# Optimization experiments

Measured on AMD Instinct MI355X. Metric: run time of the kernel, lower is better.

## Reference

```python
"""One layer of a hybrid bidirectional encoder trunk applied to two request batches
with the same parameter arrays.

Layer (pre-norm, plain residuals):
  xn = RMSNorm(x)
  [q|k|v|u|Bg|Cg|gate_logits] = xn @ w_in                (one combined projection)
  a  = 2-D neighbourhood attention(q, k, v) over the token grid (8 heads x 64)
  c  = Bg * conv3_depthwise(Cg * u)                        (short gated conv, 512 ch)
  g_a, g_c = sigmoid(gate_logits + b_gate)                 (per-channel, D_MODEL wide)
  x  = x + (g_a * (a @ w_attn_branch) + g_c * (c @ w_conv_branch)) @ w_out
  x  = x + SwiGLU(RMSNorm(x))
y = RMSNorm_final(x)

Inputs : x_prompt (BATCH, SEQ, D_MODEL), x_sample (DEC_BATCH, DEC_SEQ, D_MODEL), weights.
Outputs: (y_prompt (BATCH, SEQ, D_MODEL), y_sample (DEC_BATCH, DEC_SEQ, D_MODEL)).
"""
import jax, jax.numpy as jnp
from jax import lax
import numpy as np

D_MODEL = 1024
BATCH = 8
SEQ = 8192
DEPTH = 1
DEC_BATCH = 2
DEC_SEQ = 8192

GRID_W = 64
N_HEADS = 8
HEAD_DIM = 64
D_ATTN = N_HEADS * HEAD_DIM
D_CONV = 512
CONV_W = 3
WIN_ROWS_MAX = 8
WIN_COLS = 16
COL_BLOCK = 16
KEY_COL_BLOCK = COL_BLOCK + WIN_COLS
N_COL_BLOCKS = GRID_W // COL_BLOCK
N_BRANCHES = 2
D_IN_PROJ = 3 * D_ATTN + 3 * D_CONV + N_BRANCHES * D_MODEL
D_FF = ((8 * D_MODEL + 3 * 256 - 1) // (3 * 256)) * 256
RMS_EPS = 1e-6
NEG_INF = -1e30


def rms_norm(x, g):
    xf = x.astype(jnp.float32)
    y = xf * lax.rsqrt(jnp.mean(xf * xf, axis=-1, keepdims=True) + RMS_EPS)
    return (y * g.astype(jnp.float32)).astype(x.dtype)


def neighbourhood_attention(q, k, v, rpb):
    """q, k, v: (B, L, D_ATTN); rpb: (N_HEADS, 2*WIN_ROWS_MAX-1, 2*WIN_COLS-1).
    Each query attends to the clamped min(8, ROWS) x 16 window of grid neighbours.
    Keys/values are gathered per query grid row: the row band via dynamic_slice,
    then a 32-column key block per 16-column query block, masked to the exact window."""
    bsz, seq_len, _ = q.shape
    rows = seq_len // GRID_W
    wr = min(WIN_ROWS_MAX, rows)
    qg = q.reshape(bsz, rows, N_COL_BLOCKS, COL_BLOCK, N_HEADS, HEAD_DIM)
    kg = k.reshape(bsz, rows, GRID_W, N_HEADS, HEAD_DIM)
    vg = v.reshape(bsz, rows, GRID_W, N_HEADS, HEAD_DIM)

    j = np.arange(N_COL_BLOCKS)
    kcol = np.clip(j * COL_BLOCK - WIN_COLS // 2, 0, GRID_W - KEY_COL_BLOCK)[:, None] + np.arange(KEY_COL_BLOCK)[None, :]
    qcol = j[:, None] * COL_BLOCK + np.arange(COL_BLOCK)[None, :]
    cstart = np.clip(qcol - WIN_COLS // 2, 0, GRID_W - WIN_COLS)
    valid = (kcol[:, None, :] >= cstart[:, :, None]) & (kcol[:, None, :] < cstart[:, :, None] + WIN_COLS)
    col_idx = np.clip(kcol[:, None, :] - qcol[:, :, None] + WIN_COLS - 1, 0, 2 * WIN_COLS - 2)
    valid = jnp.asarray(valid)
    rpb_cols = rpb[:, :, col_idx]
    scale = HEAD_DIM ** -0.5

    def row_step(r):
        rs = jnp.clip(r - wr // 2, 0, rows - wr)
        qb = lax.dynamic_index_in_dim(qg, r, axis=1, keepdims=False)
        kr = lax.dynamic_slice_in_dim(kg, rs, wr, axis=1)
        vr = lax.dynamic_slice_in_dim(vg, rs, wr, axis=1)
        kb = kr[:, :, kcol]
        vb = vr[:, :, kcol]
        s = jnp.einsum('bjqhd,bwjkhd->bhjqwk', qb, kb).astype(jnp.float32) * scale
        ri = rs + jnp.arange(wr) - r + (WIN_ROWS_MAX - 1)
        bias = jnp.take(rpb_cols, ri, axis=1).transpose(0, 2, 3, 1, 4)
        s = s + bias[None].astype(jnp.float32)
        s = jnp.where(valid[None, None, :, :, None, :], s, NEG_INF)
        sh = s.shape
        p = jax.nn.softmax(s.reshape(sh[:4] + (wr * KEY_COL_BLOCK,)), axis=-1).reshape(sh)
        return jnp.einsum('bhjqwk,bwjkhd->bjqhd', p.astype(v.dtype), vb)

    out = lax.map(row_step, jnp.arange(rows))
    return out.transpose(1, 0, 2, 3, 4, 5).reshape(bsz, seq_len, D_ATTN)


def short_conv(z, w):
    """Centred depthwise width-3 convolution over positions. z: (B, L, C), w: (3, C)."""
    zp = jnp.pad(z, ((0, 0), (1, 1), (0, 0)))
    return zp[:, :-2] * w[0] + zp[:, 1:-1] * w[1] + zp[:, 2:] * w[2]


def mixer(xn, w_in, b_gate, rpb, conv_w, w_attn_branch, w_conv_branch, w_out):
    proj = jnp.einsum('bld,de->ble', xn, w_in)
    splits = np.cumsum([D_ATTN, D_ATTN, D_ATTN, D_CONV, D_CONV, D_CONV])
    q, k, v, u, bg, cg, gl = jnp.split(proj, splits, axis=-1)
    a = neighbourhood_attention(q, k, v, rpb)
    c = bg * short_conv(cg * u, conv_w)
    gates = jax.nn.sigmoid(gl + b_gate)
    g_a, g_c = jnp.split(gates, 2, axis=-1)
    merged = g_a * jnp.einsum('ble,ed->bld', a, w_attn_branch) + g_c * jnp.einsum('ble,ed->bld', c, w_conv_branch)
    return jnp.einsum('bld,de->ble', merged, w_out)


def swiglu(xn, w_ffn_in, w_ffn_down):
    h = jnp.einsum('bld,df->blf', xn, w_ffn_in)
    gate, up = jnp.split(h, 2, axis=-1)
    return jnp.einsum('blf,fd->bld', jax.nn.silu(gate) * up, w_ffn_down)


def trunk(x, norm_mix_g, w_in, b_gate, rpb, conv_w, w_attn_branch, w_conv_branch, w_out,
          norm_ffn_g, w_ffn_in, w_ffn_down, norm_final_g):
    for i in range(DEPTH):
        x = x + mixer(rms_norm(x, norm_mix_g[i]), w_in[i], b_gate[i], rpb[i], conv_w[i],
                      w_attn_branch[i], w_conv_branch[i], w_out[i])
        x = x + swiglu(rms_norm(x, norm_ffn_g[i]), w_ffn_in[i], w_ffn_down[i])
    return rms_norm(x, norm_final_g)


def setup_inputs(seed: int = 0) -> dict:
    key = jax.random.key(seed)
    ks = jax.random.split(key, 16)
    f32 = jnp.float32
    n = lambda k, shape, s: jax.random.normal(k, shape, f32) * s
    return {
        "x_prompt": n(ks[0], (BATCH, SEQ, D_MODEL), 1.0),
        "x_sample": n(ks[1], (DEC_BATCH, DEC_SEQ, D_MODEL), 1.0),
        "norm_mix_g": 1.0 + n(ks[2], (DEPTH, D_MODEL), 0.02),
        "w_in": n(ks[3], (DEPTH, D_MODEL, D_IN_PROJ), D_MODEL ** -0.5),
        "b_gate": n(ks[4], (DEPTH, N_BRANCHES * D_MODEL), 0.02),
        "rpb": n(ks[5], (DEPTH, N_HEADS, 2 * WIN_ROWS_MAX - 1, 2 * WIN_COLS - 1), 0.5),
        "conv_w": n(ks[6], (DEPTH, CONV_W, D_CONV), CONV_W ** -0.5),
        "w_attn_branch": n(ks[7], (DEPTH, D_ATTN, D_MODEL), D_ATTN ** -0.5),
        "w_conv_branch": n(ks[8], (DEPTH, D_CONV, D_MODEL), D_CONV ** -0.5),
        "w_out": n(ks[9], (DEPTH, D_MODEL, D_MODEL), D_MODEL ** -0.5),
        "norm_ffn_g": 1.0 + n(ks[10], (DEPTH, D_MODEL), 0.02),
        "w_ffn_in": n(ks[11], (DEPTH, D_MODEL, 2 * D_FF), D_MODEL ** -0.5),
        "w_ffn_down": n(ks[12], (DEPTH, D_FF, D_MODEL), D_FF ** -0.5),
        "norm_final_g": 1.0 + n(ks[13], (D_MODEL,), 0.02),
    }


def reference(x_prompt, x_sample, norm_mix_g, w_in, b_gate, rpb, conv_w, w_attn_branch,
              w_conv_branch, w_out, norm_ffn_g, w_ffn_in, w_ffn_down, norm_final_g):
    y_prompt = trunk(x_prompt, norm_mix_g, w_in, b_gate, rpb, conv_w, w_attn_branch, w_conv_branch,
                     w_out, norm_ffn_g, w_ffn_in, w_ffn_down, norm_final_g)
    y_sample = trunk(x_sample, norm_mix_g, w_in, b_gate, rpb, conv_w, w_attn_branch, w_conv_branch,
                     w_out, norm_ffn_g, w_ffn_in, w_ffn_down, norm_final_g)
    return (y_prompt, y_sample)
```

## Files before the change

kernel.hip:

```cpp
#include <hip/hip_runtime.h>
#include <hip/hip_cooperative_groups.h>
#include <cstdio>
#include <cstdint>
namespace cg = cooperative_groups;

#define DI __device__ __forceinline__
#define LAS __attribute__((address_space(3)))
typedef unsigned short bf16_t;
typedef short bf16x8 __attribute__((ext_vector_type(8)));
typedef short s16x4 __attribute__((ext_vector_type(4)));
typedef float f32x4 __attribute__((ext_vector_type(4)));
typedef float f32x2 __attribute__((ext_vector_type(2)));
typedef unsigned u32x4 __attribute__((ext_vector_type(4)));
typedef unsigned u32x2 __attribute__((ext_vector_type(2)));
typedef __bf16 bf16x2n __attribute__((ext_vector_type(2)));

constexpr int M = 81920, MP = 65536, D = 1024, DA = 512, DFF = 2816, SEQ = 8192;
constexpr int NIN = 5120, NMAIN = 4608;
constexpr float RMS_EPS = 1e-6f, LOG2E = 1.4426950408889634f;
constexpr float QSCALE = 0.125f * LOG2E;
constexpr size_t MiB = 1u << 20;
constexpr size_t WS_WIN = 1 * MiB, WS_WA = 11 * MiB, WS_WC = 12 * MiB, WS_WOUT = 13 * MiB, WS_WFI = 15 * MiB, WS_WFD = 26 * MiB;
constexpr size_t WS_RSQ1 = 32 * MiB, WS_RSQ2 = 38 * MiB;
constexpr size_t WS_G = 44 * MiB, WS_Q = 364 * MiB, WS_K = 444 * MiB, WS_VT = 524 * MiB, WS_UBC = 604 * MiB, WS_XN = 844 * MiB;
constexpr size_t WS_AC = WS_XN, WS_MG = WS_Q, WS_X1B = WS_VT, WS_ACT = WS_G, WS_END = 1004 * MiB;
constexpr int LDS_BYTES = 135168;

DI unsigned pk2(float lo, float hi) { f32x2 v = {lo, hi}; return __builtin_bit_cast(unsigned, __builtin_convertvector(v, bf16x2n)); }
DI float bf_lo(unsigned w) { return __uint_as_float(w << 16); }
DI float bf_hi(unsigned w) { return __uint_as_float(w & 0xffff0000u); }
DI float fast_sigmoid(float v) { return __builtin_amdgcn_rcpf(1.0f + __builtin_amdgcn_exp2f(-v * LOG2E)); }

namespace pg8 {
constexpr int BM = 256, BK = 64, HALF = 128, HTB = HALF * BK * 2, STAGE_BYTES = 8 * HTB, NXCD = 8, WGM = 8;
DI int lds_byte(int r, int c) { const int st = (r >> 4) * 2 + (c >> 5), rr = r & 15, cc = c & 31, ob = rr * 64 + cc * 2; return st * 1024 + (ob ^ (((ob >> 9) & 1) << 5)); }
DI void stage_rc(int b, int& R, int& C) { const int st = b / 1024, sb = b % 1024, swz = sb ^ (((sb >> 9) & 1) << 5); R = (st >> 1) * 16 + swz / 64; C = (st & 1) * 32 + (swz % 64) / 2; }
DI int perm32(int rho) { const int n = rho >> 4, i = rho & 15; return 8 * (i >> 2) + 4 * n + (i & 3); }

struct Unit { int pm, pn; };
struct Gemm { const bf16_t* A; const bf16_t* Bt; int M, N, K, lda; };

struct StaticOrder {
    int nM, nN, nwg, G, c;
    DI void init(int M_, int N_, int G_, int c_) { nM = M_ / BM; nN = N_ / BM; nwg = nM * nN; G = G_; c = c_; }
    DI bool next(int i, Unit& u) const {
        const long L = (long)i * G + c; if (L >= nwg) return false;
        int wgid = (int)L; { const int q = nwg / NXCD, r = nwg % NXCD, xcd = wgid % NXCD, off = wgid / NXCD; wgid = (xcd < r ? xcd * (q + 1) : r * (q + 1) + (xcd - r) * q) + off; }
        const int nig = WGM * nN, gid = wgid / nig, fm = gid * WGM, gsz = (nM - fm) < WGM ? (nM - fm) : WGM;
        u.pm = fm + ((wgid % nig) % gsz); u.pn = (wgid % nig) / gsz; return true;
    }
};

template <class Epi, class Sched, bool ALIGN_EPI>
DI void gemm_phase(LAS unsigned char* lds, const Gemm g, const Sched& S, const Epi& E) {
    const int tid = threadIdx.x, wid = __builtin_amdgcn_readfirstlane(tid >> 6), lane = tid & 63, wr = wid >> 2, wc = wid & 3, fr = lane & 15, fq = lane >> 4;
    const int K = g.K, nt = K / BK, lda = g.lda;
    unsigned voffA[2], voffB[2];
#pragma unroll
    for (int i = 0; i < 2; ++i) { int R, C; stage_rc(tid * 16 + i * 8192, R, C); const int Rb = Epi::PERM ? ((R & ~31) + perm32(R & 31)) : R;
        voffA[i] = (unsigned)(R * lda + C) * 2u; voffB[i] = (unsigned)(Rb * K + C) * 2u; }
    const size_t kstep = (size_t)(BK * 2);
    const size_t hstepA = (size_t)HALF * lda * 2, hstepB = (size_t)HALF * K * 2;
    const size_t tstepA = 2 * hstepA, tstepB = 2 * hstepB;
    const unsigned ldsw = (unsigned)wid * 1024u;
    const int aoff = lds_byte(wr * 64 + fr, fq * 8), boff = lds_byte(wc * 32 + fr, fq * 8);
#define PG8_SA(b, h) (((b) * 2 + (h)) * HTB)
#define PG8_SB(b, h) ((4 + (b) * 2 + (h)) * HTB)
#define PG8_STAGE(bufoff, gbase, voff) do { _Pragma("unroll") for (int _i = 0; _i < 2; ++_i) \
        __builtin_amdgcn_global_load_lds((const unsigned*)((const char*)(gbase) + (voff)[_i]), (LAS unsigned*)(lds + (bufoff) + ldsw + _i * 8192), 16, 0, 0); } while (0)
#define PG8_LDA(dst, b, h) do { _Pragma("unroll") for (int m = 0; m < 4; ++m) _Pragma("unroll") for (int k = 0; k < 2; ++k) dst[m][k] = *(const LAS bf16x8*)(lds + PG8_SA(b, h) + aoff + m * 2048 + k * 1024); } while (0)
#define PG8_LDB(dst, b, h) do { _Pragma("unroll") for (int n = 0; n < 2; ++n) _Pragma("unroll") for (int k = 0; k < 2; ++k) dst[n][k] = *(const LAS bf16x8*)(lds + PG8_SB(b, h) + boff + n * 2048 + k * 1024); } while (0)
#define PG8_MMA(ai, bj, At, Bt) do { __builtin_amdgcn_s_setprio(1); _Pragma("unroll") for (int m = 0; m < 4; ++m) _Pragma("unroll") for (int n = 0; n < 2; ++n) _Pragma("unroll") for (int k = 0; k < 2; ++k) \
        acc[ai][bj][m][n] = __builtin_amdgcn_mfma_f32_16x16x32_bf16(Bt[n][k], At[m][k], acc[ai][bj][m][n], 0, 0, 0); __builtin_amdgcn_s_setprio(0); } while (0)
#define PG8_WAIT_V(n) asm volatile("s_waitcnt vmcnt(" #n ")" ::: "memory")
#define PG8_WAIT_L(n) asm volatile("s_waitcnt lgkmcnt(" #n ")" ::: "memory")
#define PG8_BAR __builtin_amdgcn_s_barrier()
#define PG8_SCHED __builtin_amdgcn_sched_barrier(0)
    Unit cur, nxt; int ui = 0;
    if (!S.next(0, cur)) return;
    f32x4 acc[2][2][4][2];
#pragma unroll
    for (int a = 0; a < 2; ++a)
#pragma unroll
        for (int b = 0; b < 2; ++b)
#pragma unroll
            for (int m = 0; m < 4; ++m)
#pragma unroll
                for (int n = 0; n < 2; ++n) acc[a][b][m][n] = (f32x4){0.f, 0.f, 0.f, 0.f};
    bf16x8 At[4][2], B0[2][2], B1[2][2];
    const char* cA = (const char*)g.A + (size_t)cur.pm * tstepA; const char* cB = (const char*)g.Bt + (size_t)cur.pn * tstepB;
    PG8_STAGE(PG8_SB(0, 0), cB, voffB); PG8_STAGE(PG8_SB(0, 1), cB + hstepB, voffB); PG8_STAGE(PG8_SA(0, 0), cA, voffA); PG8_STAGE(PG8_SA(0, 1), cA + hstepA, voffA);
    if (wr == 1) PG8_BAR;
    PG8_WAIT_V(2); PG8_BAR;
    PG8_STAGE(PG8_SB(1, 0), cB + kstep, voffB); PG8_STAGE(PG8_SA(1, 0), cA + kstep, voffA); PG8_STAGE(PG8_SB(1, 1), cB + hstepB + kstep, voffB);
    PG8_WAIT_V(6); PG8_BAR;
    for (;;) {
        const bool has_next = S.next(ui + 1, nxt);
        const char* nA = has_next ? (const char*)g.A + (size_t)nxt.pm * tstepA : cA; const char* nB = has_next ? (const char*)g.Bt + (size_t)nxt.pn * tstepB : cB;
        for (int t = 0; t < nt; t += 2) {
            const bool last = (t == nt - 2);
            const char* a1 = cA + (size_t)(t + 1) * kstep;
            const char* a2 = last ? nA : cA + (size_t)(t + 2) * kstep; const char* b2 = last ? nB : cB + (size_t)(t + 2) * kstep;
            const char* a3 = a2 + kstep; const char* b3 = b2 + kstep;
            PG8_LDB(B0, 0, 0); PG8_LDB(B1, 0, 1); PG8_SCHED; PG8_LDA(At, 0, 0); PG8_STAGE(PG8_SA(1, 1), a1 + hstepA, voffA);
            PG8_WAIT_V(8); PG8_WAIT_L(0); PG8_BAR; PG8_MMA(0, 0, At, B0); PG8_MMA(0, 1, At, B1); PG8_BAR; PG8_SCHED;
            PG8_LDA(At, 0, 1); PG8_STAGE(PG8_SB(0, 0), b2, voffB); PG8_STAGE(PG8_SB(0, 1), b2 + hstepB, voffB); PG8_STAGE(PG8_SA(0, 0), a2, voffA);
            PG8_WAIT_V(8); PG8_WAIT_L(0); PG8_BAR; PG8_MMA(1, 0, At, B0); PG8_MMA(1, 1, At, B1); PG8_BAR; PG8_SCHED;
            PG8_LDB(B0, 1, 0); PG8_LDB(B1, 1, 1); PG8_SCHED; PG8_LDA(At, 1, 0); PG8_STAGE(PG8_SA(0, 1), a2 + hstepA, voffA);
            PG8_WAIT_V(8); PG8_WAIT_L(0); PG8_BAR; PG8_MMA(0, 0, At, B0); PG8_MMA(0, 1, At, B1); PG8_BAR; PG8_SCHED;
            PG8_LDA(At, 1, 1); PG8_STAGE(PG8_SB(1, 0), b3, voffB); PG8_STAGE(PG8_SB(1, 1), b3 + hstepB, voffB); PG8_STAGE(PG8_SA(1, 0), a3, voffA);
            PG8_WAIT_V(8); PG8_WAIT_L(0); PG8_BAR; PG8_MMA(1, 0, At, B0); PG8_MMA(1, 1, At, B1); PG8_BAR; PG8_SCHED;
        }
        if constexpr (ALIGN_EPI) { if (wr == 0) PG8_BAR; }
        E(acc, cur, wr, wc, fr, fq);
        if (!has_next) break;
#pragma unroll
        for (int a = 0; a < 2; ++a)
#pragma unroll
            for (int b = 0; b < 2; ++b)
#pragma unroll
                for (int m = 0; m < 4; ++m)
#pragma unroll
                    for (int n = 0; n < 2; ++n) acc[a][b][m][n] = (f32x4){0.f, 0.f, 0.f, 0.f};
        cur = nxt; cA = nA; cB = nB; ++ui;
        if constexpr (ALIGN_EPI) { if (wr == 1) PG8_BAR; }
    }
    PG8_WAIT_V(0);
    if constexpr (!ALIGN_EPI) { if (wr == 0) PG8_BAR; }
    PG8_BAR;
#undef PG8_SA
#undef PG8_SB
#undef PG8_STAGE
#undef PG8_LDA
#undef PG8_LDB
#undef PG8_MMA
#undef PG8_WAIT_V
#undef PG8_WAIT_L
#undef PG8_BAR
#undef PG8_SCHED
}
}
using pg8::Unit;

struct EpiProj {
    static constexpr bool PERM = true;
    bf16_t *Q, *K, *UBC, *G; const float* bgate;
    DI void operator()(const f32x4 (&acc)[2][2][4][2], const Unit& u, int wr, int wc, int fr, int fq) const {
        const int row0 = u.pm * 256 + wr * 64 + fr, cl = wc * 32 + 8 * fq, pn = u.pn;
        bf16_t* base; int ld; float sc = 1.f; bool gate = false; int gcol = 0;
        if (pn < 2) { base = Q + pn * 256; ld = 512; sc = QSCALE; }
        else if (pn < 4) { base = K + (pn - 2) * 256; ld = 512; }
        else if (pn < 10) { base = UBC + (pn - 4) * 256; ld = 1536; }
        else { base = G + (pn - 10) * 256; ld = 2048; gate = true; gcol = (pn - 10) * 256; }
        f32x4 bv[2][2];
#pragma unroll
        for (int bj = 0; bj < 2; ++bj)
#pragma unroll
            for (int n = 0; n < 2; ++n) bv[bj][n] = gate ? *(const f32x4*)(bgate + gcol + cl + bj * 128 + 4 * n) : (f32x4){0.f, 0.f, 0.f, 0.f};
#pragma unroll
        for (int ai = 0; ai < 2; ++ai)
#pragma unroll
            for (int m = 0; m < 4; ++m) { bf16_t* rowp = base + (size_t)(row0 + ai * 128 + m * 16) * ld + cl;
#pragma unroll
                for (int bj = 0; bj < 2; ++bj) { f32x4 v0 = acc[ai][bj][m][0] + bv[bj][0], v1 = acc[ai][bj][m][1] + bv[bj][1];
                    if (gate) {
#pragma unroll
                        for (int e = 0; e < 4; ++e) { v0[e] = fast_sigmoid(v0[e]); v1[e] = fast_sigmoid(v1[e]); }
                    } else { v0 = v0 * sc; v1 = v1 * sc; }
                    u32x4 w; w.x = pk2(v0[0], v0[1]); w.y = pk2(v0[2], v0[3]); w.z = pk2(v1[0], v1[1]); w.w = pk2(v1[2], v1[3]);
                    *(u32x4*)(rowp + bj * 128) = w; } }
    }
};
struct EpiVT {
    static constexpr bool PERM = true;
    bf16_t* VT;
    DI void operator()(const f32x4 (&acc)[2][2][4][2], const Unit& u, int wr, int wc, int fr, int fq) const {
        const int ch0 = u.pm * 256 + wr * 64 + fr, tokl = u.pn * 256 + wc * 32 + 8 * fq;
#pragma unroll
        for (int ai = 0; ai < 2; ++ai)
#pragma unroll
            for (int m = 0; m < 4; ++m) { const int ch = ch0 + ai * 128 + m * 16, h = ch >> 6, d = ch & 63;
#pragma unroll
                for (int bj = 0; bj < 2; ++bj) { const int tok = tokl + bj * 128, b = tok >> 13, t = tok & 8191, row = t >> 6, col = t & 63;
                    const f32x4 v0 = acc[ai][bj][m][0], v1 = acc[ai][bj][m][1];
                    u32x4 w; w.x = pk2(v0[0], v0[1]); w.y = pk2(v0[2], v0[3]); w.z = pk2(v1[0], v1[1]); w.w = pk2(v1[2], v1[3]);
                    *(u32x4*)(VT + ((((size_t)(b * 8 + h) * 128 + row) * 64 + d) * 64 + col)) = w; } }
    }
};
struct EpiBranch {
    static constexpr bool PERM = true;
    bf16_t* MG; const bf16_t* G; int second;
    DI void operator()(const f32x4 (&acc)[2][2][4][2], const Unit& u, int wr, int wc, int fr, int fq) const {
        const int row0 = u.pm * 256 + wr * 64 + fr, c0 = u.pn * 256 + wc * 32 + 8 * fq;
#pragma unroll
        for (int ai = 0; ai < 2; ++ai)
#pragma unroll
            for (int m = 0; m < 4; ++m) { const size_t row = (size_t)(row0 + ai * 128 + m * 16);
#pragma unroll
                for (int bj = 0; bj < 2; ++bj) { const int c = c0 + bj * 128;
                    const u32x4 gw = *(const u32x4*)(G + row * 2048 + second * 1024 + c);
                    f32x4 v0 = acc[ai][bj][m][0], v1 = acc[ai][bj][m][1];
                    v0[0] *= bf_lo(gw.x); v0[1] *= bf_hi(gw.x); v0[2] *= bf_lo(gw.y); v0[3] *= bf_hi(gw.y);
                    v1[0] *= bf_lo(gw.z); v1[1] *= bf_hi(gw.z); v1[2] *= bf_lo(gw.w); v1[3] *= bf_hi(gw.w);
                    u32x4* dst = (u32x4*)(MG + row * 1024 + c);
                    if (second) { const u32x4 o = *dst;
                        v0[0] += bf_lo(o.x); v0[1] += bf_hi(o.x); v0[2] += bf_lo(o.y); v0[3] += bf_hi(o.y);
                        v1[0] += bf_lo(o.z); v1[1] += bf_hi(o.z); v1[2] += bf_lo(o.w); v1[3] += bf_hi(o.w); }
                    u32x4 w; w.x = pk2(v0[0], v0[1]); w.y = pk2(v0[2], v0[3]); w.z = pk2(v1[0], v1[1]); w.w = pk2(v1[2], v1[3]);
                    *dst = w; } }
    }
};
struct EpiResid {
    static constexpr bool PERM = false;
    const float* xp; const float* xs; float* out; bf16_t* XB; float* RSQ; int inplace;
    DI void operator()(const f32x4 (&acc)[2][2][4][2], const Unit& u, int wr, int wc, int fr, int fq) const {
        const int row0 = u.pm * 256 + wr * 64 + fr, c0 = u.pn * 256 + wc * 32 + 4 * fq;
#pragma unroll
        for (int ai = 0; ai < 2; ++ai)
#pragma unroll
            for (int m = 0; m < 4; ++m) { const int row = row0 + ai * 128 + m * 16;
                const float* bp = inplace ? out + (size_t)row * 1024 : (row < MP ? xp + (size_t)row * 1024 : xs + (size_t)(row - MP) * 1024);
                float ss = 0.f;
#pragma unroll
                for (int bj = 0; bj < 2; ++bj)
#pragma unroll
                    for (int n = 0; n < 2; ++n) { const int c = c0 + bj * 128 + n * 16;
                        const f32x4 o = *(const f32x4*)(bp + c) + acc[ai][bj][m][n];
                        *(f32x4*)(out + (size_t)row * 1024 + c) = o;
                        if (XB) { u32x2 w; w.x = pk2(o[0], o[1]); w.y = pk2(o[2], o[3]); *(u32x2*)(XB + (size_t)row * 1024 + c) = w; }
                        ss += (o[0] * o[0] + o[1] * o[1]) + (o[2] * o[2] + o[3] * o[3]); }
                ss += __shfl_xor(ss, 16); ss += __shfl_xor(ss, 32);
                if (fq == 0) RSQ[(size_t)row * 16 + u.pn * 4 + wc] = ss; }
    }
};
struct EpiFfnIn {
    static constexpr bool PERM = true;
    bf16_t* ACT; const float* RSQ;
    DI void operator()(const f32x4 (&acc)[2][2][4][2], const Unit& u, int wr, int wc, int fr, int fq) const {
        const int row0 = u.pm * 256 + wr * 64 + fr, c0 = u.pn * 128 + wc * 32 + 8 * fq;
#pragma unroll
        for (int ai = 0; ai < 2; ++ai)
#pragma unroll
            for (int m = 0; m < 4; ++m) { const size_t row = (size_t)(row0 + ai * 128 + m * 16);
                const f32x4 pr = *(const f32x4*)(RSQ + row * 16 + 4 * fq);
                float s = (pr[0] + pr[1]) + (pr[2] + pr[3]); s += __shfl_xor(s, 16); s += __shfl_xor(s, 32);
                const float rs = 1.0f / sqrtf(s * (1.0f / 1024.0f) + RMS_EPS);
                float o[8];
#pragma unroll
                for (int n = 0; n < 2; ++n)
#pragma unroll
                    for (int e = 0; e < 4; ++e) { const float gt = acc[ai][0][m][n][e] * rs, up = acc[ai][1][m][n][e] * rs; o[4 * n + e] = gt * fast_sigmoid(gt) * up; }
                u32x4 w; w.x = pk2(o[0], o[1]); w.y = pk2(o[2], o[3]); w.z = pk2(o[4], o[5]); w.w = pk2(o[6], o[7]);
                *(u32x4*)(ACT + row * DFF + c0) = w; }
    }
};

DI float wave_sum(float v) {
#pragma unroll
    for (int o = 1; o < 64; o <<= 1) v += __shfl_xor(v, o);
    return v;
}
DI void transpose_item(const float* W, int K, int N, int srccol0, const float* ks, bf16_t* WT, int dstrow0, int kb, LAS float* scr, int lane) {
    const int k0 = 64 * kb;
#pragma unroll 8
    for (int i = 0; i < 32; ++i) { const int kk = 2 * i + (lane >> 5); float v = W[(size_t)(k0 + kk) * N + srccol0 + (lane & 31)]; if (ks) v *= ks[k0 + kk]; scr[kk * 33 + (lane & 31)] = v; }
    asm volatile("s_waitcnt lgkmcnt(0)" ::: "memory");
    const int c = lane & 7;
#pragma unroll
    for (int j = 0; j < 4; ++j) { const int n = (lane >> 3) + 8 * j; const LAS float* s = scr + (8 * c) * 33 + n;
        u32x4 o; o.x = pk2(s[0 * 33], s[1 * 33]); o.y = pk2(s[2 * 33], s[3 * 33]); o.z = pk2(s[4 * 33], s[5 * 33]); o.w = pk2(s[6 * 33], s[7 * 33]);
        *(u32x4*)(WT + (size_t)(dstrow0 + n) * K + k0 + 8 * c) = o; }
    asm volatile("s_waitcnt lgkmcnt(0)" ::: "memory");
}

struct Params { const float* in[14]; float* out; unsigned char* ws; int ph_lo, ph_hi; };

DI void p0_prologue(const Params& p, LAS unsigned char* lds, int gw, int NGW, int wave, int lane) {
    unsigned char* ws = p.ws;
    LAS float* scr = (LAS float*)(lds + wave * 16384);
    const float *w_in = p.in[3], *wa = p.in[7], *wc = p.in[8], *wout = p.in[9], *gffn = p.in[10], *wfi = p.in[11], *wfd = p.in[12];
    constexpr int I_IN = 16 * (NIN / 32), I_A = 8 * 32, I_C = 8 * 32, I_O = 16 * 32, I_FI = 16 * (2 * DFF / 32), I_FD = (DFF / 64) * 32;
    constexpr int NITEMS = I_IN + I_A + I_C + I_O + I_FI + I_FD;
    for (int it = gw; it < NITEMS; it += NGW) {
        int r = it;
        if (r < I_IN) { const int nblk = NIN / 32, kb = r / nblk, n0 = 32 * (r % nblk);
            const int src = n0 < 1024 ? n0 : (n0 < NMAIN ? n0 + 512 : n0 - NMAIN + 1024);
            transpose_item(w_in, D, NIN, src, nullptr, (bf16_t*)(ws + WS_WIN), n0, kb, scr, lane); continue; } r -= I_IN;
        if (r < I_A) { transpose_item(wa, DA, D, 32 * (r % 32), nullptr, (bf16_t*)(ws + WS_WA), 32 * (r % 32), r / 32, scr, lane); continue; } r -= I_A;
        if (r < I_C) { transpose_item(wc, DA, D, 32 * (r % 32), nullptr, (bf16_t*)(ws + WS_WC), 32 * (r % 32), r / 32, scr, lane); continue; } r -= I_C;
        if (r < I_O) { transpose_item(wout, D, D, 32 * (r % 32), nullptr, (bf16_t*)(ws + WS_WOUT), 32 * (r % 32), r / 32, scr, lane); continue; } r -= I_O;
        if (r < I_FI) { const int nblk = 2 * DFF / 32, kb = r / nblk, n0 = 32 * (r % nblk);
            const int pn = n0 >> 8, within = n0 & 255, src = (within >> 7) * DFF + 128 * pn + (within & 127);
            transpose_item(wfi, D, 2 * DFF, src, gffn, (bf16_t*)(ws + WS_WFI), n0, kb, scr, lane); continue; } r -= I_FI;
        transpose_item(wfd, DFF, D, 32 * (r % 32), nullptr, (bf16_t*)(ws + WS_WFD), 32 * (r % 32), r / 32, scr, lane);
    }
    const float* gm = p.in[2];
    bf16_t* XN = (bf16_t*)(ws + WS_XN);
    f32x4 gv[4];
#pragma unroll
    for (int j = 0; j < 4; ++j) gv[j] = *((const f32x4*)gm + lane + 64 * j);
    for (int row = gw; row < M; row += NGW) {
        const float* xrow = row < MP ? p.in[0] + (size_t)row * D : p.in[1] + (size_t)(row - MP) * D;
        const f32x4* xr = (const f32x4*)xrow + lane;
        f32x4 v[4]; float s = 0.f;
#pragma unroll
        for (int j = 0; j < 4; ++j) { v[j] = xr[64 * j]; s += (v[j][0] * v[j][0] + v[j][1] * v[j][1]) + (v[j][2] * v[j][2] + v[j][3] * v[j][3]); }
        const float rs = 1.0f / sqrtf(wave_sum(s) * (1.0f / D) + RMS_EPS);
        u32x2* o8 = (u32x2*)(XN + (size_t)row * D) + lane;
#pragma unroll
        for (int j = 0; j < 4; ++j) { const f32x4 y = v[j] * rs * gv[j]; u32x2 w; w.x = pk2(y[0], y[1]); w.y = pk2(y[2], y[3]); o8[64 * j] = w; }
    }
}

constexpr int TAB_PAD = 64;
DI void p2_attention(const Params& p, LAS unsigned char* lds, int tid, int wave, int lane, int G, int bx) {
    unsigned char* ws = p.ws;
    const bf16_t* Q = (const bf16_t*)(ws + WS_Q); const bf16_t* Kb = (const bf16_t*)(ws + WS_K); const bf16_t* VT = (const bf16_t*)(ws + WS_VT);
    bf16_t* AC = (bf16_t*)(ws + WS_AC);
    const float* rpb = p.in[5];
    LAS float* tab = (LAS float*)lds + TAB_PAD;
    for (int i = tid; i < 8 * 15 * 32 + 2 * TAB_PAD; i += 512) { const int k = i - TAB_PAD; float v = 0.f;
        if (k >= 0 && k < 8 * 15 * 32) { const int h = k / 480, rem = k % 480, ri = rem >> 5, ci = rem & 31; if (ci < 31) v = rpb[(h * 15 + ri) * 31 + ci] * LOG2E; }
        ((LAS float*)lds)[i] = v; }
    __syncthreads();
    const int qi = lane & 15, mq = lane >> 4;
    constexpr int NUNITS = 10 * 8 * 16;
    const int per = (NUNITS + G - 1) / G;
    const int j = wave & 3;
    const int kcol0 = j == 0 ? 0 : (j == 1 ? 8 : (j == 2 ? 24 : 32));
    const int qcol = 16 * j + qi;
    int cstart = qcol - 8; cstart = cstart < 0 ? 0 : (cstart > 48 ? 48 : cstart);
    const int t0 = kcol0 + 4 * mq - cstart;
    bool v0[4];
#pragma unroll
    for (int e = 0; e < 4; ++e) v0[e] = (t0 + e >= 0);
    const int cidx0 = kcol0 + 4 * mq - qcol + 15;
    for (int un = bx * per; un < (bx + 1) * per && un < NUNITS; ++un) {
        const int bh = un >> 4, band = un & 15, b = bh >> 3, h = bh & 7;
        for (int it = 0; it < 4; ++it) {
            const int r = band * 8 + it * 2 + (wave >> 2);
            int rs = r - 4; rs = rs < 0 ? 0 : (rs > 120 ? 120 : rs);
            const size_t qtok = (size_t)b * SEQ + r * 64 + qcol;
            bf16x8 qf[2];
#pragma unroll
            for (int ks = 0; ks < 2; ++ks) qf[ks] = *(const bf16x8*)(Q + qtok * 512 + h * 64 + ks * 32 + mq * 8);
            f32x4 s[8][2];
#pragma unroll
            for (int w = 0; w < 8; ++w) {
                const size_t ktok = (size_t)b * SEQ + (rs + w) * 64 + kcol0 + qi;
#pragma unroll
                for (int cb = 0; cb < 2; ++cb) {
                    const bf16_t* kp = Kb + (ktok + 16 * cb) * 512 + h * 64 + mq * 8;
                    const bf16x8 k0 = *(const bf16x8*)kp, k1 = *(const bf16x8*)(kp + 32);
                    f32x4 a = __builtin_amdgcn_mfma_f32_16x16x32_bf16(k0, qf[0], (f32x4){0.f, 0.f, 0.f, 0.f}, 0, 0, 0);
                    s[w][cb] = __builtin_amdgcn_mfma_f32_16x16x32_bf16(k1, qf[1], a, 0, 0, 0);
                }
            }
            const LAS float* tb = tab + h * 480 + (rs - r + 7) * 32 + cidx0;
            float mx = -1e30f;
#pragma unroll
            for (int w = 0; w < 8; ++w)
#pragma unroll
                for (int cb = 0; cb < 2; ++cb)
#pragma unroll
                    for (int e = 0; e < 4; ++e) { const bool ok = cb == 0 ? v0[e] : !v0[e];
                        const float x = ok ? s[w][cb][e] + tb[32 * w + 16 * cb + e] : -1e30f; s[w][cb][e] = x; mx = fmaxf(mx, x); }
            mx = fmaxf(mx, __shfl_xor(mx, 16)); mx = fmaxf(mx, __shfl_xor(mx, 32));
            float sum = 0.f;
#pragma unroll
            for (int w = 0; w < 8; ++w)
#pragma unroll
                for (int cb = 0; cb < 2; ++cb)
#pragma unroll
                    for (int e = 0; e < 4; ++e) { const float pe = __builtin_amdgcn_exp2f(s[w][cb][e] - mx); s[w][cb][e] = pe; sum += pe; }
            sum += __shfl_xor(sum, 16); sum += __shfl_xor(sum, 32);
            const float inv = 1.0f / sum;
            f32x4 o[4];
#pragma unroll
            for (int db = 0; db < 4; ++db) o[db] = (f32x4){0.f, 0.f, 0.f, 0.f};
            const bf16_t* vbase = VT + ((size_t)(b * 8 + h) * 128 + rs) * 4096 + qi * 64 + kcol0 + 4 * mq;
#pragma unroll
            for (int w = 0; w < 8; ++w) {
                u32x4 pw; pw.x = pk2(s[w][0][0], s[w][0][1]); pw.y = pk2(s[w][0][2], s[w][0][3]); pw.z = pk2(s[w][1][0], s[w][1][1]); pw.w = pk2(s[w][1][2], s[w][1][3]);
                const bf16x8 pf = __builtin_bit_cast(bf16x8, pw);
#pragma unroll
                for (int db = 0; db < 4; ++db) {
                    const bf16_t* vp = vbase + (size_t)w * 4096 + db * 16 * 64;
                    const u32x2 lo = *(const u32x2*)vp, hi = *(const u32x2*)(vp + 16);
                    u32x4 vw; vw.x = lo.x; vw.y = lo.y; vw.z = hi.x; vw.w = hi.y;
                    o[db] = __builtin_amdgcn_mfma_f32_16x16x32_bf16(__builtin_bit_cast(bf16x8, vw), pf, o[db], 0, 0, 0);
                }
            }
#pragma unroll
            for (int db = 0; db < 4; ++db) { const f32x4 y = o[db] * inv; u32x2 w; w.x = pk2(y[0], y[1]); w.y = pk2(y[2], y[3]);
                *(u32x2*)(AC + qtok * 1024 + h * 64 + db * 16 + 4 * mq) = w; }
        }
    }
}
DI void p2_conv(const Params& p, int gtid, int nthreads) {
    unsigned char* ws = p.ws;
    const bf16_t* UBC = (const bf16_t*)(ws + WS_UBC); bf16_t* AC = (bf16_t*)(ws + WS_AC);
    const float* cw = p.in[6];
    for (int idx = gtid; idx < M * 64; idx += nthreads) {
        const int tok = idx >> 6, c8 = (idx & 63) * 8, t = tok & (SEQ - 1);
        const bf16_t* rp = UBC + (size_t)tok * 1536 + c8;
        const u32x4 zero = {0u, 0u, 0u, 0u};
        const u32x4 u1 = *(const u32x4*)rp, g1 = *(const u32x4*)(rp + 1024), bg = *(const u32x4*)(rp + 512);
        const u32x4 u0 = t > 0 ? *(const u32x4*)(rp - 1536) : zero, g0 = t > 0 ? *(const u32x4*)(rp - 1536 + 1024) : zero;
        const u32x4 u2 = t < SEQ - 1 ? *(const u32x4*)(rp + 1536) : zero, g2 = t < SEQ - 1 ? *(const u32x4*)(rp + 1536 + 1024) : zero;
        const f32x4 w0a = *(const f32x4*)(cw + c8), w0b = *(const f32x4*)(cw + c8 + 4), w1a = *(const f32x4*)(cw + 512 + c8), w1b = *(const f32x4*)(cw + 512 + c8 + 4),
                    w2a = *(const f32x4*)(cw + 1024 + c8), w2b = *(const f32x4*)(cw + 1024 + c8 + 4);
        float o[8];
#pragma unroll
        for (int e = 0; e < 4; ++e) {
            const float wl0 = e < 2 ? w0a[2 * e] : w0b[2 * e - 4], wh0 = e < 2 ? w0a[2 * e + 1] : w0b[2 * e - 3];
            const float wl1 = e < 2 ? w1a[2 * e] : w1b[2 * e - 4], wh1 = e < 2 ? w1a[2 * e + 1] : w1b[2 * e - 3];
            const float wl2 = e < 2 ? w2a[2 * e] : w2b[2 * e - 4], wh2 = e < 2 ? w2a[2 * e + 1] : w2b[2 * e - 3];
            o[2 * e]     = bf_lo(bg[e]) * (wl0 * bf_lo(u0[e]) * bf_lo(g0[e]) + wl1 * bf_lo(u1[e]) * bf_lo(g1[e]) + wl2 * bf_lo(u2[e]) * bf_lo(g2[e]));
            o[2 * e + 1] = bf_hi(bg[e]) * (wh0 * bf_hi(u0[e]) * bf_hi(g0[e]) + wh1 * bf_hi(u1[e]) * bf_hi(g1[e]) + wh2 * bf_hi(u2[e]) * bf_hi(g2[e]));
        }
        u32x4 w; w.x = pk2(o[0], o[1]); w.y = pk2(o[2], o[3]); w.z = pk2(o[4], o[5]); w.w = pk2(o[6], o[7]);
        *(u32x4*)(AC + (size_t)tok * 1024 + 512 + c8) = w;
    }
}

DI void p7_final(const Params& p, int gw, int NGW, int lane) {
    const float* RSQ = (const float*)(p.ws + WS_RSQ2); const float* gf = p.in[13];
    f32x4 gv[4];
#pragma unroll
    for (int j = 0; j < 4; ++j) gv[j] = *((const f32x4*)gf + lane + 64 * j);
    for (int row = gw; row < M; row += NGW) {
        float s = lane < 16 ? RSQ[(size_t)row * 16 + lane] : 0.f;
#pragma unroll
        for (int o = 1; o < 16; o <<= 1) s += __shfl_xor(s, o);
        s = __shfl(s, 0);
        const float rs = 1.0f / sqrtf(s * (1.0f / D) + RMS_EPS);
        f32x4* xr = (f32x4*)(p.out + (size_t)row * D) + lane;
#pragma unroll
        for (int j = 0; j < 4; ++j) xr[64 * j] = xr[64 * j] * rs * gv[j];
    }
}

__global__ void __launch_bounds__(512, 2) fwd_megakernel(Params p) {
    extern __shared__ __attribute__((aligned(16))) unsigned char lds_raw[];
    LAS unsigned char* lds = (LAS unsigned char*)lds_raw;
    cg::grid_group grid = cg::this_grid();
    const int tid = threadIdx.x, lane = tid & 63, wave = __builtin_amdgcn_readfirstlane(tid >> 6);
    const int G = gridDim.x, bx = blockIdx.x;
    const int gw = bx * 8 + wave, NGW = G * 8;
    unsigned char* ws = p.ws;
    const int lo = p.ph_lo, hi = p.ph_hi;
#define IN(k) (lo <= (k) && (k) < hi)
#define SEAM(k) do { if (IN(k) && IN((k) + 1)) grid.sync(); } while (0)
    bf16_t* XN = (bf16_t*)(ws + WS_XN); bf16_t* Wt_in = (bf16_t*)(ws + WS_WIN);

    if (IN(0)) { p0_prologue(p, lds, gw, NGW, wave, lane); }
    SEAM(0);
    if (IN(1)) {
        { pg8::Gemm g{XN, Wt_in, M, NMAIN, D, D}; pg8::StaticOrder S; S.init(M, NMAIN, G, bx);
          EpiProj E{(bf16_t*)(ws + WS_Q), (bf16_t*)(ws + WS_K), (bf16_t*)(ws + WS_UBC), (bf16_t*)(ws + WS_G), p.in[4]};
          pg8::gemm_phase<EpiProj, pg8::StaticOrder, true>(lds, g, S, E); }
        { pg8::Gemm g{Wt_in + (size_t)NMAIN * D, XN, DA, M, D, D}; pg8::StaticOrder S; S.init(DA, M, G, bx);
          EpiVT E{(bf16_t*)(ws + WS_VT)};
          pg8::gemm_phase<EpiVT, pg8::StaticOrder, true>(lds, g, S, E); }
    }
    SEAM(1);
    if (IN(2)) { p2_conv(p, bx * 512 + tid, G * 512); p2_attention(p, lds, tid, wave, lane, G, bx); __syncthreads(); }
    SEAM(2);
    if (IN(3)) {
        { pg8::Gemm g{(bf16_t*)(ws + WS_AC), (bf16_t*)(ws + WS_WA), M, D, DA, D}; pg8::StaticOrder S; S.init(M, D, G, bx);
          EpiBranch E{(bf16_t*)(ws + WS_MG), (const bf16_t*)(ws + WS_G), 0};
          pg8::gemm_phase<EpiBranch, pg8::StaticOrder, true>(lds, g, S, E); }
        { pg8::Gemm g{(bf16_t*)(ws + WS_AC) + DA, (bf16_t*)(ws + WS_WC), M, D, DA, D}; pg8::StaticOrder S; S.init(M, D, G, bx);
          EpiBranch E{(bf16_t*)(ws + WS_MG), (const bf16_t*)(ws + WS_G), 1};
          pg8::gemm_phase<EpiBranch, pg8::StaticOrder, true>(lds, g, S, E); }
    }
    SEAM(3);
    if (IN(4)) {
        pg8::Gemm g{(bf16_t*)(ws + WS_MG), (bf16_t*)(ws + WS_WOUT), M, D, D, D}; pg8::StaticOrder S; S.init(M, D, G, bx);
        EpiResid E{p.in[0], p.in[1], p.out, (bf16_t*)(ws + WS_X1B), (float*)(ws + WS_RSQ1), 0};
        pg8::gemm_phase<EpiResid, pg8::StaticOrder, true>(lds, g, S, E);
    }
    SEAM(4);
    if (IN(5)) {
        pg8::Gemm g{(bf16_t*)(ws + WS_X1B), (bf16_t*)(ws + WS_WFI), M, 2 * DFF, D, D}; pg8::StaticOrder S; S.init(M, 2 * DFF, G, bx);
        EpiFfnIn E{(bf16_t*)(ws + WS_ACT), (const float*)(ws + WS_RSQ1)};
        pg8::gemm_phase<EpiFfnIn, pg8::StaticOrder, true>(lds, g, S, E);
    }
    SEAM(5);
    if (IN(6)) {
        pg8::Gemm g{(bf16_t*)(ws + WS_ACT), (bf16_t*)(ws + WS_WFD), M, D, DFF, DFF}; pg8::StaticOrder S; S.init(M, D, G, bx);
        EpiResid E{nullptr, nullptr, p.out, nullptr, (float*)(ws + WS_RSQ2), 1};
        pg8::gemm_phase<EpiResid, pg8::StaticOrder, true>(lds, g, S, E);
    }
    SEAM(6);
    if (IN(7)) { p7_final(p, gw, NGW, lane); }
#undef IN
#undef SEAM
}

extern "C" void kernel_launch(void* const* d_in, const int* in_sizes, int n_in, void* d_out, int out_size, void* d_ws, size_t ws_size, hipStream_t stream) {
    static int grid_blocks = 0;
    if (grid_blocks == 0) {
        if (n_in != 14 || in_sizes[0] != MP * D || in_sizes[1] != (M - MP) * D || out_size != M * D || ws_size < WS_END) {
            fprintf(stderr, "kernel_launch: unexpected shapes / workspace (n_in %d, ws %zu); nothing launched\n", n_in, ws_size); grid_blocks = -1; return; }
        int dev = 0, cus = 0, per_cu = 0;
        (void)hipGetDevice(&dev);
        (void)hipDeviceGetAttribute(&cus, hipDeviceAttributeMultiprocessorCount, dev);
        (void)hipFuncSetAttribute((const void*)fwd_megakernel, hipFuncAttributeMaxDynamicSharedMemorySize, LDS_BYTES);
        (void)hipOccupancyMaxActiveBlocksPerMultiprocessor(&per_cu, (const void*)fwd_megakernel, 512, LDS_BYTES);
        (void)hipGetLastError();
        if (per_cu < 1) per_cu = 1;
        grid_blocks = cus * per_cu;
    }
    if (grid_blocks < 0) return;
    Params p{};
    for (int i = 0; i < 14; ++i) p.in[i] = (const float*)d_in[i];
    p.out = (float*)d_out; p.ws = (unsigned char*)d_ws; p.ph_lo = 0; p.ph_hi = 8;
    void* args[] = {&p};
    hipError_t e = hipLaunchCooperativeKernel((const void*)fwd_megakernel, dim3(grid_blocks), dim3(512), args, LDS_BYTES, stream);
    if (e != hipSuccess) fprintf(stderr, "cooperative launch failed: %s (grid %d)\n", hipGetErrorString(e), grid_blocks);
}
```

Before: 3.581 ms.

## Replace grid syncs with hierarchical per-XCD barrier and batch epilogue loads

Replaces cooperative grid.sync at most phase seams with a custom two-level barrier: blocks first arrive on a per-XCD counter, then one representative per XCD joins a top-level counter. It also hoists global loads ahead of compute in the branch, residual and FFN-in epilogues, and makes the RMSNorm row loops handle two rows per wave. The aim is to cut grid-wide barrier latency and expose more memory-level parallelism in epilogues. In exchange it adds a memset of the barrier words before each launch, spin-timeout escape logic that could silently break correctness, and an assumption that the barrier words at the start of the workspace are otherwise unused.

Result: faster. 3.408 ms (-4.8%).

```diff
diff --git a/kernel.hip b/kernel.hip
--- a/kernel.hip
+++ b/kernel.hip
@@ -193,21 +193,25 @@
     DI void operator()(const f32x4 (&acc)[2][2][4][2], const Unit& u, int wr, int wc, int fr, int fq) const {
         const int row0 = u.pm * 256 + wr * 64 + fr, c0 = u.pn * 256 + wc * 32 + 8 * fq;
 #pragma unroll
-        for (int ai = 0; ai < 2; ++ai)
-#pragma unroll
-            for (int m = 0; m < 4; ++m) { const size_t row = (size_t)(row0 + ai * 128 + m * 16);
-#pragma unroll
-                for (int bj = 0; bj < 2; ++bj) { const int c = c0 + bj * 128;
-                    const u32x4 gw = *(const u32x4*)(G + row * 2048 + second * 1024 + c);
+        for (int ai = 0; ai < 2; ++ai) {
+            u32x4 gw[4][2], ow[4][2];
+#pragma unroll
+            for (int m = 0; m < 4; ++m)
+#pragma unroll
+                for (int bj = 0; bj < 2; ++bj) { const size_t row = (size_t)(row0 + ai * 128 + m * 16); const int c = c0 + bj * 128;
+                    gw[m][bj] = *(const u32x4*)(G + row * 2048 + second * 1024 + c);
+                    ow[m][bj] = second ? *(const u32x4*)(MG + row * 1024 + c) : (u32x4){0u, 0u, 0u, 0u}; }
+#pragma unroll
+            for (int m = 0; m < 4; ++m)
+#pragma unroll
+                for (int bj = 0; bj < 2; ++bj) { const size_t row = (size_t)(row0 + ai * 128 + m * 16); const int c = c0 + bj * 128;
+                    const u32x4 g = gw[m][bj], o = ow[m][bj];
                     f32x4 v0 = acc[ai][bj][m][0], v1 = acc[ai][bj][m][1];
-                    v0[0] *= bf_lo(gw.x); v0[1] *= bf_hi(gw.x); v0[2] *= bf_lo(gw.y); v0[3] *= bf_hi(gw.y);
-                    v1[0] *= bf_lo(gw.z); v1[1] *= bf_hi(gw.z); v1[2] *= bf_lo(gw.w); v1[3] *= bf_hi(gw.w);
-                    u32x4* dst = (u32x4*)(MG + row * 1024 + c);
-                    if (second) { const u32x4 o = *dst;
-                        v0[0] += bf_lo(o.x); v0[1] += bf_hi(o.x); v0[2] += bf_lo(o.y); v0[3] += bf_hi(o.y);
-                        v1[0] += bf_lo(o.z); v1[1] += bf_hi(o.z); v1[2] += bf_lo(o.w); v1[3] += bf_hi(o.w); }
+                    v0[0] = v0[0] * bf_lo(g.x) + bf_lo(o.x); v0[1] = v0[1] * bf_hi(g.x) + bf_hi(o.x); v0[2] = v0[2] * bf_lo(g.y) + bf_lo(o.y); v0[3] = v0[3] * bf_hi(g.y) + bf_hi(o.y);
+                    v1[0] = v1[0] * bf_lo(g.z) + bf_lo(o.z); v1[1] = v1[1] * bf_hi(g.z) + bf_hi(o.z); v1[2] = v1[2] * bf_lo(g.w) + bf_lo(o.w); v1[3] = v1[3] * bf_hi(g.w) + bf_hi(o.w);
                     u32x4 w; w.x = pk2(v0[0], v0[1]); w.y = pk2(v0[2], v0[3]); w.z = pk2(v1[0], v1[1]); w.w = pk2(v1[2], v1[3]);
-                    *dst = w; } }
+                    *(u32x4*)(MG + row * 1024 + c) = w; }
+        }
     }
 };
 struct EpiResid {
@@ -216,21 +220,29 @@
     DI void operator()(const f32x4 (&acc)[2][2][4][2], const Unit& u, int wr, int wc, int fr, int fq) const {
         const int row0 = u.pm * 256 + wr * 64 + fr, c0 = u.pn * 256 + wc * 32 + 4 * fq;
 #pragma unroll
-        for (int ai = 0; ai < 2; ++ai)
+        for (int ai = 0; ai < 2; ++ai) {
+            f32x4 xv[4][2][2];
 #pragma unroll
             for (int m = 0; m < 4; ++m) { const int row = row0 + ai * 128 + m * 16;
                 const float* bp = inplace ? out + (size_t)row * 1024 : (row < MP ? xp + (size_t)row * 1024 : xs + (size_t)(row - MP) * 1024);
+#pragma unroll
+                for (int bj = 0; bj < 2; ++bj)
+#pragma unroll
+                    for (int n = 0; n < 2; ++n) xv[m][bj][n] = *(const f32x4*)(bp + c0 + bj * 128 + n * 16); }
+#pragma unroll
+            for (int m = 0; m < 4; ++m) { const int row = row0 + ai * 128 + m * 16;
                 float ss = 0.f;
 #pragma unroll
                 for (int bj = 0; bj < 2; ++bj)
 #pragma unroll
                     for (int n = 0; n < 2; ++n) { const int c = c0 + bj * 128 + n * 16;
-                        const f32x4 o = *(const f32x4*)(bp + c) + acc[ai][bj][m][n];
+                        const f32x4 o = xv[m][bj][n] + acc[ai][bj][m][n];
                         *(f32x4*)(out + (size_t)row * 1024 + c) = o;
                         if (XB) { u32x2 w; w.x = pk2(o[0], o[1]); w.y = pk2(o[2], o[3]); *(u32x2*)(XB + (size_t)row * 1024 + c) = w; }
                         ss += (o[0] * o[0] + o[1] * o[1]) + (o[2] * o[2] + o[3] * o[3]); }
                 ss += __shfl_xor(ss, 16); ss += __shfl_xor(ss, 32);
                 if (fq == 0) RSQ[(size_t)row * 16 + u.pn * 4 + wc] = ss; }
+        }
     }
 };
 struct EpiFfnIn {
@@ -238,12 +250,17 @@
     bf16_t* ACT; const float* RSQ;
     DI void operator()(const f32x4 (&acc)[2][2][4][2], const Unit& u, int wr, int wc, int fr, int fq) const {
         const int row0 = u.pm * 256 + wr * 64 + fr, c0 = u.pn * 128 + wc * 32 + 8 * fq;
+        f32x4 pr[2][4];
 #pragma unroll
         for (int ai = 0; ai < 2; ++ai)
 #pragma unroll
+            for (int m = 0; m < 4; ++m) pr[ai][m] = *(const f32x4*)(RSQ + (size_t)(row0 + ai * 128 + m * 16) * 16 + 4 * fq);
+#pragma unroll
+        for (int ai = 0; ai < 2; ++ai)
+#pragma unroll
             for (int m = 0; m < 4; ++m) { const size_t row = (size_t)(row0 + ai * 128 + m * 16);
-                const f32x4 pr = *(const f32x4*)(RSQ + row * 16 + 4 * fq);
-                float s = (pr[0] + pr[1]) + (pr[2] + pr[3]); s += __shfl_xor(s, 16); s += __shfl_xor(s, 32);
+                const f32x4 q = pr[ai][m];
+                float s = (q[0] + q[1]) + (q[2] + q[3]); s += __shfl_xor(s, 16); s += __shfl_xor(s, 32);
                 const float rs = 1.0f / sqrtf(s * (1.0f / 1024.0f) + RMS_EPS);
                 float o[8];
 #pragma unroll
@@ -299,16 +316,21 @@
     f32x4 gv[4];
 #pragma unroll
     for (int j = 0; j < 4; ++j) gv[j] = *((const f32x4*)gm + lane + 64 * j);
-    for (int row = gw; row < M; row += NGW) {
+    for (int row = 2 * gw; row < M; row += 2 * NGW) {
         const float* xrow = row < MP ? p.in[0] + (size_t)row * D : p.in[1] + (size_t)(row - MP) * D;
         const f32x4* xr = (const f32x4*)xrow + lane;
-        f32x4 v[4]; float s = 0.f;
-#pragma unroll
-        for (int j = 0; j < 4; ++j) { v[j] = xr[64 * j]; s += (v[j][0] * v[j][0] + v[j][1] * v[j][1]) + (v[j][2] * v[j][2] + v[j][3] * v[j][3]); }
-        const float rs = 1.0f / sqrtf(wave_sum(s) * (1.0f / D) + RMS_EPS);
+        f32x4 v[2][4]; float s0 = 0.f, s1 = 0.f;
+#pragma unroll
+        for (int j = 0; j < 4; ++j) { v[0][j] = xr[64 * j]; v[1][j] = xr[256 + 64 * j]; }
+#pragma unroll
+        for (int j = 0; j < 4; ++j) { s0 += (v[0][j][0] * v[0][j][0] + v[0][j][1] * v[0][j][1]) + (v[0][j][2] * v[0][j][2] + v[0][j][3] * v[0][j][3]);
+                                      s1 += (v[1][j][0] * v[1][j][0] + v[1][j][1] * v[1][j][1]) + (v[1][j][2] * v[1][j][2] + v[1][j][3] * v[1][j][3]); }
+        const float rs0 = 1.0f / sqrtf(wave_sum(s0) * (1.0f / D) + RMS_EPS), rs1 = 1.0f / sqrtf(wave_sum(s1) * (1.0f / D) + RMS_EPS);
         u32x2* o8 = (u32x2*)(XN + (size_t)row * D) + lane;
 #pragma unroll
-        for (int j = 0; j < 4; ++j) { const f32x4 y = v[j] * rs * gv[j]; u32x2 w; w.x = pk2(y[0], y[1]); w.y = pk2(y[2], y[3]); o8[64 * j] = w; }
+        for (int j = 0; j < 4; ++j) { const f32x4 y0 = v[0][j] * rs0 * gv[j], y1 = v[1][j] * rs1 * gv[j];
+            u32x2 w0, w1; w0.x = pk2(y0[0], y0[1]); w0.y = pk2(y0[2], y0[3]); w1.x = pk2(y1[0], y1[1]); w1.y = pk2(y1[2], y1[3]);
+            o8[64 * j] = w0; o8[256 + 64 * j] = w1; }
     }
 }
 
@@ -429,16 +451,81 @@
     f32x4 gv[4];
 #pragma unroll
     for (int j = 0; j < 4; ++j) gv[j] = *((const f32x4*)gf + lane + 64 * j);
-    for (int row = gw; row < M; row += NGW) {
-        float s = lane < 16 ? RSQ[(size_t)row * 16 + lane] : 0.f;
+    for (int row = 2 * gw; row < M; row += 2 * NGW) {
+        float s = lane < 32 ? RSQ[(size_t)row * 16 + lane] : 0.f;
 #pragma unroll
         for (int o = 1; o < 16; o <<= 1) s += __shfl_xor(s, o);
-        s = __shfl(s, 0);
-        const float rs = 1.0f / sqrtf(s * (1.0f / D) + RMS_EPS);
+        const float sa = __shfl(s, 0), sb = __shfl(s, 16);
+        const float rs0 = 1.0f / sqrtf(sa * (1.0f / D) + RMS_EPS), rs1 = 1.0f / sqrtf(sb * (1.0f / D) + RMS_EPS);
         f32x4* xr = (f32x4*)(p.out + (size_t)row * D) + lane;
-#pragma unroll
-        for (int j = 0; j < 4; ++j) xr[64 * j] = xr[64 * j] * rs * gv[j];
-    }
+        f32x4 v[2][4];
+#pragma unroll
+        for (int j = 0; j < 4; ++j) { v[0][j] = xr[64 * j]; v[1][j] = xr[256 + 64 * j]; }
+#pragma unroll
+        for (int j = 0; j < 4; ++j) { xr[64 * j] = v[0][j] * rs0 * gv[j]; xr[256 + 64 * j] = v[1][j] * rs1 * gv[j]; }
+    }
+}
+
+
+#define XB_TMO      128
+#define XB_XCNT(j)  (256  + 64 * (j))
+#define XB_XSUB(j)  (1280 + 64 * (j))
+#define XB_XGEN(j)  (2304 + 64 * (j))
+#define XB_TOP      3328
+#define XB_TOPGEN   3392
+#define XCD_BAR_WORDS 3456
+#define XB_SPIN_CAP (1u << 18)
+DI unsigned xb_ld(unsigned* p)              { return __hip_atomic_load(p, __ATOMIC_RELAXED, __HIP_MEMORY_SCOPE_AGENT); }
+DI unsigned xb_add(unsigned* p, unsigned v) { return __hip_atomic_fetch_add(p, v, __ATOMIC_RELAXED, __HIP_MEMORY_SCOPE_AGENT); }
+DI unsigned xb_xcc_id() { return (unsigned)__builtin_amdgcn_s_getreg((3 << 11) | 20) & 0xFu; }
+#define XB_SPIN(cond, bar) do { unsigned _sp = 0; while (cond) { __builtin_amdgcn_s_sleep(1); \
+    if ((++_sp & 255u) == 0u) { if (xb_ld(&(bar)[XB_TMO])) break; if (_sp > XB_SPIN_CAP) { atomicAdd(&(bar)[XB_TMO], 1u); break; } } } } while (0)
+struct XcdBarrier { unsigned* bar; unsigned x; volatile LAS unsigned* st; };
+DI XcdBarrier xcd_barrier_post(unsigned* bar, volatile LAS unsigned* st) {
+    XcdBarrier b; b.bar = bar; b.x = xb_xcc_id(); b.st = st;
+    if (threadIdx.x == 0) (void)xb_add(&bar[XB_XCNT(b.x)], 1u);
+    return b;
+}
+DI void xcd_barrier_complete(unsigned* bar, unsigned x, unsigned& nloc, unsigned& nx) {
+    const unsigned G = gridDim.x * gridDim.y * gridDim.z;
+    unsigned sum, cnt, mine, sp = 0u;
+    for (;;) {
+        sum = 0u; cnt = 0u; mine = 0u;
+#pragma unroll
+        for (unsigned j = 0; j < 16; ++j) { const unsigned c = xb_ld(&bar[XB_XCNT(j)]); sum += c; cnt += (c > 0u) ? 1u : 0u; mine = (j == x) ? c : mine; }
+        if (sum == G) break;
+        __builtin_amdgcn_s_sleep(1);
+        if ((++sp & 255u) == 0u) { if (xb_ld(&bar[XB_TMO])) break; if (sp > XB_SPIN_CAP) { atomicAdd(&bar[XB_TMO], 1u); break; } }
+    }
+    nloc = mine > 0u ? mine : 1u; nx = cnt > 0u ? cnt : 1u;
+}
+DI void xcd_barrier(const XcdBarrier& b) {
+    asm volatile("s_waitcnt vmcnt(0)" ::: "memory");
+    __syncthreads();
+    if (threadIdx.x == 0) {
+        unsigned* bar = b.bar;
+        __builtin_amdgcn_s_waitcnt(0);
+        unsigned nloc = b.st[0], nx = b.st[1];
+        if (nloc == 0u) { xcd_barrier_complete(bar, b.x, nloc, nx); b.st[0] = nloc; b.st[1] = nx; }
+        const unsigned old = xb_add(&bar[XB_XSUB(b.x)], 1u);
+        const unsigned gen = old / nloc;
+        if (old + 1u == (gen + 1u) * nloc) {
+            __builtin_amdgcn_fence(__ATOMIC_RELEASE, "agent");
+            asm volatile("s_waitcnt vmcnt(0)" ::: "memory");
+            const unsigned og = xb_add(&bar[XB_TOP], 1u);
+            const unsigned tg = og / nx;
+            if (og + 1u == (tg + 1u) * nx) xb_add(&bar[XB_TOPGEN], 1u);
+            else XB_SPIN(xb_ld(&bar[XB_TOPGEN]) == tg, bar);
+            __builtin_amdgcn_fence(__ATOMIC_ACQUIRE, "agent");
+            xb_add(&bar[XB_XGEN(b.x)], 1u);
+            asm volatile("s_waitcnt vmcnt(0)" ::: "memory");
+        } else {
+            XB_SPIN(xb_ld(&bar[XB_XGEN(b.x)]) == gen, bar);
+            __builtin_amdgcn_fence(__ATOMIC_ACQUIRE, "agent");
+            asm volatile("s_waitcnt vmcnt(0)" ::: "memory");
+        }
+    }
+    __syncthreads();
 }
 
 __global__ void __launch_bounds__(512, 2) fwd_megakernel(Params p) {
@@ -451,7 +538,11 @@
     unsigned char* ws = p.ws;
     const int lo = p.ph_lo, hi = p.ph_hi;
 #define IN(k) (lo <= (k) && (k) < hi)
-#define SEAM(k) do { if (IN(k) && IN((k) + 1)) grid.sync(); } while (0)
+#define SEAM(k) do { if (IN(k) && IN((k) + 1)) { if ((k) == 0) grid.sync(); else xcd_barrier(xbar); } } while (0)
+    volatile LAS unsigned* misc = (volatile LAS unsigned*)(lds + 131072);
+    if (tid < 16) misc[tid] = 0u;
+    __syncthreads();
+    const XcdBarrier xbar = xcd_barrier_post((unsigned*)ws, misc + 8);
     bf16_t* XN = (bf16_t*)(ws + WS_XN); bf16_t* Wt_in = (bf16_t*)(ws + WS_WIN);
 
     if (IN(0)) { p0_prologue(p, lds, gw, NGW, wave, lane); }
@@ -514,6 +605,7 @@
         grid_blocks = cus * per_cu;
     }
     if (grid_blocks < 0) return;
+    if (hipMemsetAsync(d_ws, 0, 16384, stream) != hipSuccess) { fprintf(stderr, "kernel_launch: memset of the barrier words failed\n"); return; }
     Params p{};
     for (int i = 0; i < 14; ++i) p.in[i] = (const float*)d_in[i];
     p.out = (float*)d_out; p.ws = (unsigned char*)d_ws; p.ph_lo = 0; p.ph_hi = 8;
```
